# Kernel tuning notes

Measured on AMD Instinct MI355X. Metric: run time of the kernel, lower is better.

Reference implementation:

```python
import math
import jax
import jax.numpy as jnp
from jax import lax

D_MODEL = 1024
BATCH = 4
SEQ = 4096
DEPTH = 4

F32 = jnp.float32
GRID_W = 64
CTX_LEN = 256
N_MIXERS = 3
N_LAYERS_RWKV = (DEPTH + 2) // 3
N_LAYERS_NA = (DEPTH + 1) // 3
N_LAYERS_S5 = DEPTH // 3
D_INNER = D_MODEL
NORM_EPS = 1e-6

RWKV_HEAD_DIM = 64
RWKV_HEADS = D_INNER // RWKV_HEAD_DIM
RWKV_DECAY_LORA = 64
RWKV_ICLR_LORA = 64
RWKV_GN_EPS = 64e-5
RWKV_N_MIX = 6

NA_HEAD_DIM = 64
NA_HEADS = D_INNER // NA_HEAD_DIM
NA_KH_MAX = 8
NA_KW = 16

S5_GROUP = 16
S5_GROUPS = D_INNER // S5_GROUP
S5_STATE = 64
S5_DT_MIN = 1e-3
S5_DT_MAX = 1e-1


def _rms_norm(x, g):
    xf = x.astype(F32)
    y = xf * lax.rsqrt(jnp.mean(xf * xf, axis=-1, keepdims=True) + NORM_EPS)
    return (y * g.astype(F32)).astype(x.dtype)


def _head_rms(x, g):
    xf = x.astype(F32)
    y = xf * lax.rsqrt(jnp.mean(xf * xf, axis=-1, keepdims=True) + NORM_EPS)
    return (y * g.astype(F32)).astype(x.dtype)


def _head_l2norm(x, n_heads):
    xf = x.astype(F32).reshape(x.shape[:-1] + (n_heads, -1))
    n = jnp.sqrt(jnp.sum(xf * xf, axis=-1, keepdims=True))
    return (xf / jnp.maximum(n, 1e-12)).reshape(x.shape)


def _centred_shift(h):
    prev = jnp.pad(h[:, :-1], ((0, 0), (1, 0), (0, 0)))
    nxt = jnp.pad(h[:, 1:], ((0, 0), (0, 1), (0, 0)))
    return 0.5 * (prev + nxt)


def _seg_flip(a, n_ctx, axis):
    a_c, a_l = jnp.split(a, [n_ctx], axis=axis)
    return jnp.concatenate([jnp.flip(a_c, axis), jnp.flip(a_l, axis)], axis=axis)


def _rwkv7_step(state, inp):
    r, w, k, v, kk, a = inp
    sa = jnp.einsum("dbhvk,dbhk->dbhv", state, kk)
    state = (state * w[..., None, :] - sa[..., None] * (kk * a)[..., None, :]
             + v[..., None] * k[..., None, :])
    return state, jnp.einsum("dbhvk,dbhk->dbhv", state, r)


def _complex_affine_combine(e1, e2):
    a1r, a1i, b1r, b1i = e1
    a2r, a2i, b2r, b2i = e2
    return (a2r * a1r - a2i * a1i,
            a2r * a1i + a2i * a1r,
            a2r * b1r - a2i * b1i + b2r,
            a2r * b1i + a2i * b1r + b2i)


def _rwkv7_mixer(hc, hx, mu, w_rkvg, w0, w1, w2, a0, a1, a2, k_k, k_a, r_k,
                 ln_w, ln_b, w_out, need_ctx):
    dt = hx.dtype
    n_ctx = hc.shape[1]
    h = jnp.concatenate([hc, hx], axis=1)
    bsz, t_all, _ = h.shape
    xx = jnp.concatenate([_centred_shift(hc), _centred_shift(hx)], axis=1) - h
    xs = h[None] + xx[None] * mu[:, None, None, :]
    r, k, v, g = jnp.einsum("nbtd,nde->nbte", xs[:4], w_rkvg)
    dec_lora = jnp.einsum("sbtr,sre->sbte",
                          jnp.tanh(jnp.einsum("btd,sdr->sbtr", xs[4], w1)), w2)
    w_log = -jax.nn.softplus(-(w0[:, None, None, :] + dec_lora).astype(F32)) - 0.5
    decay = jnp.exp(-jnp.exp(w_log))
    iclr = jax.nn.sigmoid((a0[:, None, None, :] + jnp.einsum(
        "sbtr,sre->sbte", jnp.einsum("btd,sdr->sbtr", xs[5], a1), a2)).astype(F32))
    kk = _head_l2norm(k * k_k, RWKV_HEADS)
    k_dir = k.astype(F32)[None] * (1.0 + (iclr - 1.0) * k_a.astype(F32))

    def to_scan(a):
        a = jnp.stack([a[0], _seg_flip(a[1], n_ctx, 1)]).astype(F32)
        return a.reshape(2, bsz, t_all, RWKV_HEADS, RWKV_HEAD_DIM).transpose(2, 0, 1, 3, 4)

    def shared(a):
        return to_scan(jnp.stack([a, a]))

    s0 = jnp.zeros((2, bsz, RWKV_HEADS, RWKV_HEAD_DIM, RWKV_HEAD_DIM), F32)
    _, y = lax.scan(_rwkv7_step, s0, (shared(r), to_scan(decay), to_scan(k_dir),
                                      shared(v), shared(kk), to_scan(iclr)))
    y = y.transpose(1, 2, 0, 3, 4)
    y = y[0] + _seg_flip(y[1], n_ctx, 1)
    if not need_ctx:
        y, r, k, v, g = (a[:, n_ctx:] for a in (y, r, k, v, g))

    def heads(a):
        return a.astype(F32).reshape(a.shape[0], a.shape[1], RWKV_HEADS, RWKV_HEAD_DIM)

    mean = jnp.mean(y, axis=-1, keepdims=True)
    var = jnp.mean(jnp.square(y - mean), axis=-1, keepdims=True)
    yn = ((y - mean) * lax.rsqrt(var + RWKV_GN_EPS)
          * ln_w.astype(F32).reshape(RWKV_HEADS, RWKV_HEAD_DIM)
          + ln_b.astype(F32).reshape(RWKV_HEADS, RWKV_HEAD_DIM))
    bonus = jnp.sum(heads(r) * heads(k) * r_k.astype(F32), axis=-1, keepdims=True) * heads(v)
    o = (yn + bonus).reshape(bsz, -1, D_INNER) * jax.nn.silu(g.astype(F32))
    o = o.astype(dt) @ w_out
    if need_ctx:
        return o[:, :n_ctx], o[:, n_ctx:]
    return None, o


def _na_mixer(hc, hx, w_in, q_g, k_g, rpb, w_out, need_ctx):
    dt = hx.dtype
    bsz, n_lat, _ = hx.shape
    n_ctx = hc.shape[1]
    rows = n_lat // GRID_W
    kh = min(NA_KH_MAX, rows)
    n_nb = kh * NA_KW
    scale = NA_HEAD_DIM ** -0.5

    def project(h):
        q, k, v, z = jnp.split(h @ w_in, 4, axis=-1)
        split = lambda a: a.reshape(a.shape[0], a.shape[1], NA_HEADS, NA_HEAD_DIM)
        return _head_rms(split(q), q_g), _head_rms(split(k), k_g), split(v), z

    qc, kc, vc, zc = project(hc)
    qx, kx, vx, zx = project(hx)
    kc_h = kc.transpose(0, 2, 1, 3)
    vc_h = vc.transpose(0, 2, 1, 3)
    grid = lambda a: a.reshape(bsz, rows, GRID_W, NA_HEADS, NA_HEAD_DIM).transpose(0, 3, 1, 2, 4)
    qg, kg, vg = grid(qx), grid(kx), grid(vx)

    row_start = jnp.clip(jnp.arange(rows) - kh // 2, 0, rows - kh)
    cols = jnp.arange(GRID_W)
    col_idx = (jnp.clip(cols - NA_KW // 2, 0, GRID_W - NA_KW)[:, None]
               + jnp.arange(NA_KW)[None, :])
    rpb_cols = rpb[:, :, col_idx - cols[:, None] + NA_KW - 1].astype(F32)

    def row_block(i):
        r0 = row_start[i]
        qi = lax.dynamic_index_in_dim(qg, i, axis=2, keepdims=False)
        k_nb = lax.dynamic_slice_in_dim(kg, r0, kh, axis=2)[:, :, :, col_idx]
        v_nb = lax.dynamic_slice_in_dim(vg, r0, kh, axis=2)[:, :, :, col_idx]
        bias = jnp.take(rpb_cols, r0 + jnp.arange(kh) - i + NA_KH_MAX - 1,
                        axis=1).transpose(0, 2, 1, 3)
        s_nb = jnp.einsum("bhqd,bhrqcd->bhqrc", qi, k_nb).astype(F32) * scale + bias[None]
        s_ctx = jnp.einsum("bhqd,bhld->bhql", qi, kc_h).astype(F32) * scale
        p = jax.nn.softmax(jnp.concatenate(
            [s_nb.reshape(bsz, NA_HEADS, GRID_W, n_nb), s_ctx], axis=-1), axis=-1).astype(dt)
        p_nb = p[..., :n_nb].reshape(bsz, NA_HEADS, GRID_W, kh, NA_KW)
        return (jnp.einsum("bhqrc,bhrqcd->bhqd", p_nb, v_nb)
                + jnp.einsum("bhql,bhld->bhqd", p[..., n_nb:], vc_h))

    o_x = lax.map(row_block, jnp.arange(rows))
    o_x = o_x.transpose(1, 0, 3, 2, 4).reshape(bsz, n_lat, D_INNER)
    out_x = (o_x * jax.nn.silu(zx)) @ w_out
    if not need_ctx:
        return None, out_x
    qc_h = qc.transpose(0, 2, 1, 3)
    p_c = jax.nn.softmax(jnp.einsum("bhqd,bhkd->bhqk", qc_h, kc_h).astype(F32) * scale,
                         axis=-1).astype(dt)
    o_c = jnp.einsum("bhqk,bhkd->bhqd", p_c, vc_h).transpose(0, 2, 1, 3).reshape(bsz, n_ctx, D_INNER)
    return (o_c * jax.nn.silu(zc)) @ w_out, out_x


def _s5_mixer(hc, hx, w_in, lam_re, lam_im, log_dt, b_re, b_im, c_re, c_im, d_skip,
              w_glu, b_glu, w_out, need_ctx):
    dt = hx.dtype
    n_ctx = hc.shape[1]
    h = jnp.concatenate([hc, hx], axis=1)
    bsz, t_all, _ = h.shape
    u, z = jnp.split(h @ w_in, 2, axis=-1)
    u_t = jnp.swapaxes(u.astype(F32).reshape(bsz, t_all, S5_GROUPS, S5_GROUP), 0, 1)
    br, bi = b_re.astype(F32), b_im.astype(F32)
    cr, ci = c_re.astype(F32), c_im.astype(F32)
    y = jnp.zeros_like(u_t)
    for s in range(2):
        lr, li = lam_re[s].astype(F32), lam_im[s].astype(F32)
        step = jnp.exp(log_dt[s].astype(F32))[:, None]
        mag = jnp.exp(lr * step)
        ar, ai = mag * jnp.cos(li * step), mag * jnp.sin(li * step)
        den = lr * lr + li * li
        qr = ((ar - 1.0) * lr + ai * li) / den
        qi = (ai * lr - (ar - 1.0) * li) / den
        bbr = qr[..., None] * br - qi[..., None] * bi
        bbi = qr[..., None] * bi + qi[..., None] * br
        u_s = u_t if s == 0 else _seg_flip(u_t, n_ctx, 0)
        bu_r = jnp.einsum("gpc,tbgc->tbgp", bbr, u_s)
        bu_i = jnp.einsum("gpc,tbgc->tbgp", bbi, u_s)
        a_shape = (t_all, 1, S5_GROUPS, S5_STATE)
        _, _, xr, xi = lax.associative_scan(
            _complex_affine_combine,
            (jnp.broadcast_to(ar, a_shape), jnp.broadcast_to(ai, a_shape), bu_r, bu_i), axis=0)
        y_s = jnp.einsum("gcp,tbgp->tbgc", cr, xr) - jnp.einsum("gcp,tbgp->tbgc", ci, xi)
        y = y + (y_s if s == 0 else _seg_flip(y_s, n_ctx, 0))
    y = jnp.swapaxes(y, 0, 1).reshape(bsz, t_all, D_INNER) + d_skip.astype(F32) * u.astype(F32)
    if not need_ctx:
        y, z = y[:, n_ctx:], z[:, n_ctx:]
    y = jax.nn.gelu(y).astype(dt)
    y = y * jax.nn.sigmoid(y @ w_glu + b_glu)
    o = (y * jax.nn.silu(z)) @ w_out
    if need_ctx:
        return o[:, :n_ctx], o[:, n_ctx:]
    return None, o


def setup_inputs(seed: int = 0) -> dict:
    key = jax.random.key(seed)
    keys = iter(jax.random.split(key, 64))
    nrm = lambda shape, s: jax.random.normal(next(keys), shape, F32) * s
    D, E = D_MODEL, D_INNER
    na, nb, nc = N_LAYERS_RWKV, N_LAYERS_NA, N_LAYERS_S5
    inp = {}
    inp["x"] = nrm((BATCH, SEQ, D), 1.0)
    inp["c"] = nrm((BATCH, D), 1.0)
    inp["ctx"] = nrm((BATCH, CTX_LEN, D), 1.0)
    inp["c_ctx"] = nrm((D,), 1.0)
    inp["norm_g"] = 1.0 + nrm((DEPTH, D), 0.02)
    inp["w_mod"] = nrm((DEPTH, D, 3 * D), 0.5 * D ** -0.5)
    inp["b_mod"] = nrm((DEPTH, 3 * D), 0.02)
    inp["rwkv_mu"] = jax.random.uniform(next(keys), (na, RWKV_N_MIX, D), F32)
    inp["rwkv_w_rkvg"] = nrm((na, 4, D, E), D ** -0.5)
# ... rest of the reference not shown
```

## Files before the change

kernel.hip:

```cpp
#include <hip/hip_runtime.h>
#include <hip/hip_cooperative_groups.h>
#include <cstdio>
#include <cstdint>
namespace cg = cooperative_groups;

namespace pg8 {
#define PG8_LAS __attribute__((address_space(3)))
typedef unsigned short bf16_t;
typedef short bf16x8 __attribute__((ext_vector_type(8)));
typedef float f32x4 __attribute__((ext_vector_type(4)));
typedef unsigned u32x4 __attribute__((ext_vector_type(4)));
constexpr int BM = 256, BK = 64, HALF = 128, HTB = HALF * BK * 2  , STAGE_BYTES = 8 * HTB, NXCD = 8, WGM = 8;

__host__ __device__ __forceinline__ int lds_byte(int r, int c) { const int st = (r >> 4) * 2 + (c >> 5), rr = r & 15, cc = c & 31, ob = rr * 64 + cc * 2; return st * 1024 + (ob ^ (((ob >> 9) & 1) << 5)); }
__host__ __device__ __forceinline__ void stage_rc(int b, int& R, int& C) { const int st = b / 1024, sb = b % 1024, swz = sb ^ (((sb >> 9) & 1) << 5); R = (st >> 1) * 16 + swz / 64; C = (st & 1) * 32 + (swz % 64) / 2; }
__host__ __device__ __forceinline__ int perm32(int rho) { const int n = rho >> 4, i = rho & 15; return 8 * (i >> 2) + 4 * n + (i & 3); }

struct Unit { int pm, pn; };
struct Gemm { const bf16_t* A; const bf16_t* Bt; int M, N, K; };

struct ListOrder {
    int n, G, c, mode, nN;
    __device__ __forceinline__ bool next(int i, Unit& u) const {
        const int L = i * G + c; if (L >= n) return false;
// ... 109 lines not shown
            PG8_STAGE(PG8_SB(1, 1), b3 + hstep, voffB);
            PG8_WAIT_V(6); PG8_BAR; PG8_MMA(1, 1, At, B1); PG8_BAR;
            }
        }
        if constexpr (ALIGN_EPI) { if (wr == 0) PG8_BAR; }
        if constexpr (!Epi::AFTER_DRAIN) { E(acc, cur, wr, wc, fr, fq); S.done(cur); }
        if (!has_next) break;
#pragma unroll
        for (int a = 0; a < 2; ++a)
#pragma unroll
            for (int b = 0; b < 2; ++b)
#pragma unroll
                for (int m = 0; m < 4; ++m)
#pragma unroll
                    for (int n = 0; n < 2; ++n) acc[a][b][m][n] = (f32x4){0.f, 0.f, 0.f, 0.f};
        cur = nxt; cA = nA; cB = nB; ++ui;
        if constexpr (ALIGN_EPI) { if (wr == 1) PG8_BAR; }
    }
    PG8_WAIT_V(0);
    if constexpr (!ALIGN_EPI) { if (wr == 0) PG8_BAR; }
    PG8_BAR;
    if constexpr (Epi::AFTER_DRAIN) { E.fused(acc, cur, wr, wc, fr, fq, lds, wid, lane); S.done(cur); }
#undef PG8_SA
#undef PG8_SB
#undef PG8_STAGE
#undef PG8_LDA
#undef PG8_LDB
#undef PG8_MMA
#undef PG8_WAIT_V
#undef PG8_WAIT_L
#undef PG8_BAR
#undef PG8_SCHED
}
}

constexpr int NB = 4, SEQ = 4096, CTXL = 256, TB = SEQ + CTXL  , NT = NB * TB  , D = 1024, NMT = NT / 256  ;
constexpr int NWAVES = 8, NTHR = 512, GRID = 256;
constexpr size_t MiB = 1u << 20;
constexpr size_t OFF_MOD = 0, OFF_S5A = 256 * 1024, OFF_BAR = 512 * 1024, OFF_BB = 1 * MiB, OFF_L2T = 2 * MiB, OFF_CTX = 3 * MiB, OFF_WT = 7 * MiB, OFF_R0 = 18 * MiB, RSZ = 34 * MiB;
constexpr size_t WS_NEED = OFF_R0 + 7 * RSZ;
constexpr int LDS_BYTES = 147456;

typedef unsigned short bf16;
typedef float f32x4 __attribute__((ext_vector_type(4)));
typedef short bf16x8 __attribute__((ext_vector_type(8)));
typedef unsigned u32x4 __attribute__((ext_vector_type(4)));
typedef unsigned u32x2 __attribute__((ext_vector_type(2)));

__device__ __forceinline__ float bf2f(unsigned v) { return __builtin_bit_cast(float, v << 16); }
__device__ __forceinline__ unsigned f2bf(float f) { unsigned u = __builtin_bit_cast(unsigned, f); return (u + 0x7fffu + ((u >> 16) & 1u)) >> 16; }
__device__ __forceinline__ unsigned f2bf_hw(float f) { unsigned r; asm("v_cvt_pk_bf16_f32 %0, %1, %1" : "=v"(r) : "v"(f)); return r & 0xffffu; }
__device__ __forceinline__ unsigned pk2(float lo, float hi) { unsigned r; asm("v_cvt_pk_bf16_f32 %0, %1, %2" : "=v"(r) : "v"(lo), "v"(hi)); return r; }
__device__ __forceinline__ float lo_bf(unsigned w) { return __builtin_bit_cast(float, w << 16); }
__device__ __forceinline__ float hi_bf(unsigned w) { return __builtin_bit_cast(float, w & 0xffff0000u); }
__device__ __forceinline__ void store8(bf16* p, f32x4 a, f32x4 b) { u32x4 w; w.x = pk2(a.x, a.y); w.y = pk2(a.z, a.w); w.z = pk2(b.x, b.y); w.w = pk2(b.z, b.w); *(u32x4*)p = w; }
__device__ __forceinline__ float sigm(float x) { return __builtin_amdgcn_rcpf(1.f + __expf(-x)); }
__device__ __forceinline__ float tanh_fast(float x) { return 1.f - 2.f * __builtin_amdgcn_rcpf(1.f + __expf(2.f * x)); }
__device__ __forceinline__ float silu(float x) { return x * __builtin_amdgcn_rcpf(1.f + __expf(-x)); }
__device__ __forceinline__ unsigned cvt_pk_bf16(float lo, float hi) { unsigned r; asm("v_cvt_pk_bf16_f32 %0, %1, %2" : "=v"(r) : "v"(lo), "v"(hi)); return r; }
__device__ __forceinline__ bf16x8 pack8(const float (&f)[8]) { u32x4 h; h.x = pk2(f[0], f[1]); h.y = pk2(f[2], f[3]); h.z = pk2(f[4], f[5]); h.w = pk2(f[6], f[7]); return __builtin_bit_cast(bf16x8, h); }
__device__ __forceinline__ void split8(const float (&f)[8], bf16x8& hi, bf16x8& lo) {
    u32x4 h, l;
#pragma unroll
    for (int i = 0; i < 4; ++i) { const unsigned hw = cvt_pk_bf16(f[2 * i], f[2 * i + 1]); h[i] = hw; l[i] = cvt_pk_bf16(f[2 * i] - lo_bf(hw), f[2 * i + 1] - hi_bf(hw)); }
    hi = __builtin_bit_cast(bf16x8, h); lo = __builtin_bit_cast(bf16x8, l);
}
template <int CTRL> __device__ __forceinline__ float dppf(float x) { return __builtin_bit_cast(float, __builtin_amdgcn_update_dpp(0, __builtin_bit_cast(int, x), CTRL, 0xF, 0xF, false)); }
__device__ __forceinline__ float allred16(float x) { x += dppf<0x128>(x); x += dppf<0x124>(x); x += dppf<0x122>(x); x += dppf<0x121>(x); return x; }
__device__ __forceinline__ float wave_sum(float v) {
    v = allred16(v);
    const float s0 = __builtin_bit_cast(float, __builtin_amdgcn_readlane(__builtin_bit_cast(int, v), 0)), s1 = __builtin_bit_cast(float, __builtin_amdgcn_readlane(__builtin_bit_cast(int, v), 16));
    const float s2 = __builtin_bit_cast(float, __builtin_amdgcn_readlane(__builtin_bit_cast(int, v), 32)), s3 = __builtin_bit_cast(float, __builtin_amdgcn_readlane(__builtin_bit_cast(int, v), 48));
    return (s0 + s1) + (s2 + s3);
}
__device__ __forceinline__ int tokof(int s, int q) { return s == 0 ? q : (q < CTXL ? (CTXL - 1 - q) : (TB + CTXL - 1 - q)); }

struct Args { const float* in[38]; float* out; unsigned char* ws; int ph_lo, ph_hi; };

struct Fr {
    const Args* a; unsigned char* lds; unsigned char* ws; int tid, lane, wave, gw;
    __device__ __forceinline__ bf16* R(int i) const { return (bf16*)(ws + OFF_R0 + (size_t)i * RSZ); }
    __device__ __forceinline__ float* mod(int l) const { return (float*)(ws + OFF_MOD) + l * 5 * 3072; }
    __device__ __forceinline__ bf16* WT() const { return (bf16*)(ws + OFF_WT); }
    __device__ __forceinline__ float* ctxbuf() const { return (float*)(ws + OFF_CTX); }
};
__device__ __forceinline__ const float* xrow(const Fr& F, int l, int m) {
    const int b = m / TB, t = m - b * TB;
    if (t < CTXL) return (l == 0 ? F.a->in[2] : F.ctxbuf()) + (size_t)(b * CTXL + t) * D;
    return (l == 0 ? F.a->in[0] : F.a->out) + (size_t)(b * SEQ + t - CTXL) * D;
}

struct FRkv {
    bf16* o0; bf16* o1; bf16* lm;
    __device__ __forceinline__ void operator()(const pg8::Unit& u, int rl, int cl, f32x4 v0, f32x4 v1) const {
        const int nn = u.pm / NMT, pm = u.pm - nn * NMT; const size_t row = (size_t)pm * 256 + rl;
        if (nn < 2) { const int col = (u.pn - nn * 4) * 256 + cl; store8((nn ? o1 : o0) + row * D + col, v0, v1); }
        else if (cl < 128) {
            if (nn == 2) { v0.x = tanh_fast(v0.x); v0.y = tanh_fast(v0.y); v0.z = tanh_fast(v0.z); v0.w = tanh_fast(v0.w); v1.x = tanh_fast(v1.x); v1.y = tanh_fast(v1.y); v1.z = tanh_fast(v1.z); v1.w = tanh_fast(v1.w); }
            store8(lm + row * 256 + (nn - 2) * 128 + cl, v0, v1);
        }
    }
};
struct FResid {
    const float* xo; const float* co; float* xn; float* cn; const float* modl;
    __device__ __forceinline__ void operator()(const pg8::Unit& u, int rl, int cl, f32x4 v0, f32x4 v1) const {
        const int b = u.pm / 17, j = u.pm - 17 * b, col = u.pn * 256 + cl;
        const float* src; float* dst; const float* gate;
        if (j == 0) { const size_t off = (size_t)(b * CTXL + rl) * D + col; src = co + off; dst = cn + off; gate = modl + 4 * 3072 + 2048 + col; }
        else { const size_t off = (size_t)(b * SEQ + (j - 1) * 256 + rl) * D + col; src = xo + off; dst = xn + off; gate = modl + b * 3072 + 2048 + col; }
        const f32x4 a0 = *(const f32x4*)src, a1 = *(const f32x4*)(src + 4), g0 = *(const f32x4*)gate, g1 = *(const f32x4*)(gate + 4);
        *(f32x4*)dst = a0 + g0 * v0; *(f32x4*)(dst + 4) = a1 + g1 * v1;
    }
};
struct FNaIn {
    bf16* q; bf16* k; bf16* vt; bf16* z;
    __device__ __forceinline__ void operator()(const pg8::Unit& u, int rl, int cl, f32x4 v0, f32x4 v1) const {
        const int sel = u.pn >> 2, col = (u.pn & 3) * 256 + cl; const size_t row = (size_t)u.pm * 256 + rl;
        if (sel == 2) {
            const int b = u.pm / 17, t = (u.pm - 17 * b) * 256 + rl, head = col >> 6, d = col & 63;
            bf16* p = vt + ((size_t)(b * 16 + head) * 64 + d) * TB + t;
            const unsigned w0 = pk2(v0.x, v0.y), w1 = pk2(v0.z, v0.w), w2 = pk2(v1.x, v1.y), w3 = pk2(v1.z, v1.w);
            p[0] = (bf16)w0; p[TB] = (bf16)(w0 >> 16); p[2 * TB] = (bf16)w1; p[3 * TB] = (bf16)(w1 >> 16);
            p[4 * TB] = (bf16)w2; p[5 * TB] = (bf16)(w2 >> 16); p[6 * TB] = (bf16)w3; p[7 * TB] = (bf16)(w3 >> 16);
        } else { bf16* o = q + (size_t)sel * (RSZ / 2); store8(o + row * D + col, v0, v1); }
    }
};
struct FS5In {
    bf16* uo; bf16* z;
    __device__ __forceinline__ void operator()(const pg8::Unit& u, int rl, int cl, f32x4 v0, f32x4 v1) const {
        const size_t row = (size_t)u.pm * 256 + rl;
        if (u.pn < 4) store8(uo + row * D + u.pn * 256 + cl, v0, v1);
        else store8(z + row * D + (u.pn - 4) * 256 + cl, v0, v1);
    }
};
struct FGlu {
    const bf16* y; const bf16* z; const float* bias; bf16* o;
    __device__ __forceinline__ void operator()(const pg8::Unit& u, int rl, int cl, f32x4 v0, f32x4 v1) const {
        const int col = u.pn * 256 + cl; const size_t off = ((size_t)u.pm * 256 + rl) * D + col;
        const u32x4 yw = *(const u32x4*)(y + off), zw = *(const u32x4*)(z + off);
        const f32x4 b0 = *(const f32x4*)(bias + col), b1 = *(const f32x4*)(bias + col + 4);
        f32x4 r0, r1;
        r0.x = lo_bf(yw.x) * sigm(v0.x + b0.x) * silu(lo_bf(zw.x)); r0.y = hi_bf(yw.x) * sigm(v0.y + b0.y) * silu(hi_bf(zw.x));
        r0.z = lo_bf(yw.y) * sigm(v0.z + b0.z) * silu(lo_bf(zw.y)); r0.w = hi_bf(yw.y) * sigm(v0.w + b0.w) * silu(hi_bf(zw.y));
        r1.x = lo_bf(yw.z) * sigm(v1.x + b1.x) * silu(lo_bf(zw.z)); r1.y = hi_bf(yw.z) * sigm(v1.y + b1.y) * silu(hi_bf(zw.z));
        r1.z = lo_bf(yw.w) * sigm(v1.z + b1.z) * silu(lo_bf(zw.w)); r1.w = hi_bf(yw.w) * sigm(v1.w + b1.w) * silu(hi_bf(zw.w));
        store8(o + off, r0, r1);
    }
};

template <class F> __device__ __forceinline__ void run_gemm(const Fr& Fm, const bf16* A, const bf16* Bt, int K, int nunits, int mode, int nN, const F& f) {
    pg8::Gemm g{A, Bt, 0, 0, K}; const int bx = (int)blockIdx.x, cxcd = (gridDim.x == 256) ? (bx & 7) * 32 + (bx >> 3) : bx;
    pg8::ListOrder S{nunits, (int)gridDim.x, cxcd, mode, nN}; pg8::EpiT<F> E{f};
    pg8::gemm_phase<pg8::EpiT<F>, pg8::ListOrder, true, true>((PG8_LAS unsigned char*)Fm.lds, g, S, E);
}

__device__ __forceinline__ void transpose_item(const float* W, int K, int N, bf16* WT, int row_off, float* scr, int item, int lane) {
    const int nblk = N / 32, kb = item / nblk, nb = item % nblk, k0 = 64 * kb, n0 = 32 * nb;
    f32x4 v[8];
#pragma unroll
    for (int i = 0; i < 8; ++i) v[i] = *(const f32x4*)(W + (size_t)(k0 + 8 * i + (lane >> 3)) * N + n0 + 4 * (lane & 7));
#pragma unroll
    for (int i = 0; i < 8; ++i) { float* d = scr + (8 * i + (lane >> 3)) * 33 + 4 * (lane & 7); d[0] = v[i].x; d[1] = v[i].y; d[2] = v[i].z; d[3] = v[i].w; }
    asm volatile("s_waitcnt lgkmcnt(0)" ::: "memory");
    const int c = lane & 7;
#pragma unroll
    for (int j = 0; j < 4; ++j) { const int n = (lane >> 3) + 8 * j; const float* s = scr + (8 * c) * 33 + n;
        u32x4 o; o.x = pk2(s[0 * 33], s[1 * 33]); o.y = pk2(s[2 * 33], s[3 * 33]); o.z = pk2(s[4 * 33], s[5 * 33]); o.w = pk2(s[6 * 33], s[7 * 33]);
        *(u32x4*)(WT + (size_t)(row_off + n0 + n) * K + k0 + 8 * c) = o; }
    asm volatile("s_waitcnt lgkmcnt(0)" ::: "memory");
}
__device__ __forceinline__ void conv_mat(const Fr& F, const float* W, int K, int N, bf16* WT, int row_off) {
    float* scr = (float*)(F.lds + F.wave * 16384);
    const int nitems = (K / 64) * (N / 32);
    for (int it = F.gw; it < nitems; it += GRID * NWAVES) transpose_item(W, K, N, WT, row_off, scr, it, F.lane);
}
__device__ __forceinline__ void conv_rwkv(const Fr& F, int j) {
    const float* rkvg = F.a->in[8] + (size_t)j * 4 * D * D;
    conv_mat(F, rkvg, D, D, F.WT(), 0); conv_mat(F, rkvg + (size_t)D * D, D, D, F.WT(), 1024);
    conv_mat(F, rkvg + (size_t)2 * D * D, D, D, F.WT(), 2560); conv_mat(F, rkvg + (size_t)3 * D * D, D, D, F.WT(), 3584);
    for (int s = 0; s < 2; ++s) {
        conv_mat(F, F.a->in[10] + (size_t)(j * 2 + s) * D * 64, D, 64, F.WT(), 2048 + 64 * s);
        conv_mat(F, F.a->in[13] + (size_t)(j * 2 + s) * D * 64, D, 64, F.WT(), 2304 + 64 * s);
        conv_mat(F, F.a->in[11] + (size_t)(j * 2 + s) * 64 * D, 64, D, (bf16*)(F.ws + OFF_L2T) + (size_t)s * D * 64, 0);
        conv_mat(F, F.a->in[14] + (size_t)(j * 2 + s) * 64 * D, 64, D, (bf16*)(F.ws + OFF_L2T) + (size_t)(2 + s) * D * 64, 0);
    }
    conv_mat(F, F.a->in[20] + (size_t)j * D * D, D, D, F.WT(), 4608);
}

__device__ __forceinline__ void phase_mod(const Fr& F) {
    float* sc = (float*)F.lds;
    float* red = sc + 5120;
    for (int i = F.tid; i < 5120; i += NTHR) { const int j = i >> 10, k = i & 1023; const float v = j < 4 ? F.a->in[1][j * D + k] : F.a->in[3][k]; sc[i] = silu(v); }
    __syncthreads();
    for (int task = blockIdx.x; task < 192; task += gridDim.x) {
        const int l = task / 48, n0 = (task - l * 48) * 64;
        const float* wm = F.a->in[5] + (size_t)l * D * 3072 + n0 + F.lane;
        float acc[5] = {0.f, 0.f, 0.f, 0.f, 0.f};
#pragma unroll 16
        for (int kk = 0; kk < 128; ++kk) { const int k = F.wave * 128 + kk; const float w = wm[(size_t)k * 3072];
#pragma unroll
            for (int j = 0; j < 5; ++j) acc[j] += sc[j * 1024 + k] * w; }
#pragma unroll
        for (int j = 0; j < 5; ++j) red[(F.wave * 5 + j) * 64 + F.lane] = acc[j];
        __syncthreads();
        if (F.tid < 320) { const int j = F.tid >> 6, ln = F.tid & 63; float s = F.a->in[6][l * 3072 + n0 + ln];
            for (int w = 0; w < 8; ++w) s += red[(w * 5 + j) * 64 + ln];
            F.mod(l)[j * 3072 + n0 + ln] = s; }
        __syncthreads();
    }
}

template <int NR> __device__ __forceinline__ void load_rows(const Fr& F, int l, int m0, int mlo, int mhi, f32x4 (&h)[NR][4]) {
#pragma unroll
    for (int r = 0; r < NR; ++r) {
        const int m = m0 + r; const bool valid = m >= mlo && m < mhi;
        const f32x4* xr = (const f32x4*)xrow(F, l, valid ? m : mlo) + F.lane;
#pragma unroll
        for (int j = 0; j < 4; ++j) h[r][j] = valid ? xr[64 * j] : (f32x4){0.f, 0.f, 0.f, 0.f};
    }
}
template <int NR> __device__ __forceinline__ void norm_rows(const Fr& F, int l, int m0, f32x4 (&h)[NR][4]) {
    const int b = m0 / TB, t = m0 - b * TB; const float* md = F.mod(l) + (t < CTXL ? 4 : b) * 3072;
    f32x4 gs[4], sh[4];
#pragma unroll
    for (int j = 0; j < 4; ++j) { const f32x4 g = ((const f32x4*)(F.a->in[4] + l * D) + F.lane)[64 * j], sc = ((const f32x4*)(md + 1024) + F.lane)[64 * j]; gs[j] = g * (sc + 1.f); sh[j] = ((const f32x4*)md + F.lane)[64 * j]; }
    float ss[NR];
#pragma unroll
    for (int r = 0; r < NR; ++r) { ss[r] = 0.f;
#pragma unroll
        for (int j = 0; j < 4; ++j) ss[r] += (h[r][j].x * h[r][j].x + h[r][j].y * h[r][j].y) + (h[r][j].z * h[r][j].z + h[r][j].w * h[r][j].w); }
#pragma unroll
    for (int r = 0; r < NR; ++r) { const float rstd = 1.f / sqrtf(wave_sum(ss[r]) * (1.f / D) + 1e-6f);
#pragma unroll
        for (int j = 0; j < 4; ++j) h[r][j] = (h[r][j] * rstd) * gs[j] + sh[j]; }
}
__device__ __forceinline__ void store_row_bf16(bf16* orow, int lane, const f32x4 (&v)[4]) {
    u32x2* o = (u32x2*)orow + lane;
#pragma unroll
    for (int j = 0; j < 4; ++j) { u32x2 w; w.x = pk2(v[j].x, v[j].y); w.y = pk2(v[j].z, v[j].w); o[64 * j] = w; }
}
__device__ __forceinline__ void phase_norm_plain(const Fr& F, int l) {
    for (int run = F.gw; run < NT / 4; run += GRID * NWAVES) {
        const int m0 = run * 4; f32x4 h[4][4];
        load_rows<4>(F, l, m0, 0, NT, h); norm_rows<4>(F, l, m0, h);
#pragma unroll
        for (int r = 0; r < 4; ++r) store_row_bf16(F.R(0) + (size_t)(m0 + r) * D, F.lane, h[r]);
    }
}
__device__ __forceinline__ void phase_norm_mix(const Fr& F, int l, int jr, int nmix, int n0, int n1, int n2, int n3) {
    const int nidx[4] = {n0, n1, n2, n3};
    for (int run = F.gw; run < NT / 4; run += GRID * NWAVES) {
        const int m0 = run * 4, b = m0 / TB, t0 = m0 - b * TB, seg_lo = b * TB + (t0 < CTXL ? 0 : CTXL), seg_hi = b * TB + (t0 < CTXL ? CTXL : TB);
        f32x4 h[6][4];
        load_rows<6>(F, l, m0 - 1, seg_lo, seg_hi, h); norm_rows<6>(F, l, m0, h);
        if (m0 - 1 < seg_lo) {
#pragma unroll
            for (int j = 0; j < 4; ++j) h[0][j] = (f32x4){0.f, 0.f, 0.f, 0.f}; }
        if (m0 + 4 >= seg_hi) {
#pragma unroll
            for (int j = 0; j < 4; ++j) h[5][j] = (f32x4){0.f, 0.f, 0.f, 0.f}; }
#pragma unroll
        for (int q = 0; q < 4; ++q) if (q < nmix) {
            f32x4 mu[4];
#pragma unroll
            for (int j = 0; j < 4; ++j) mu[j] = ((const f32x4*)(F.a->in[7] + (size_t)(jr * 6 + nidx[q]) * D) + F.lane)[64 * j];
#pragma unroll
            for (int r = 0; r < 4; ++r) { f32x4 o[4];
#pragma unroll
                for (int j = 0; j < 4; ++j) o[j] = h[r + 1][j] + ((h[r][j] + h[r + 2][j]) * 0.5f - h[r + 1][j]) * mu[j];
// ... 387 lines not shown
#pragma unroll
        for (int k = 0; k < 4; ++k) { const float x = y[k]; y[k] = 0.5f * x * (1.f + tanh_fast(0.7978845608f * (x + 0.044715f * x * x * x))); }
        u32x2 o; o.x = pk2(y[0], y[1]); o.y = pk2(y[2], y[3]); *(u32x2*)(F.R(0) + e) = o;
    }
}

#define LAS __attribute__((address_space(3)))
#define XB_TMO      128
#define XB_XCNT(j)  (256  + 64 * (j))
#define XB_XSUB(j)  (1280 + 64 * (j))
#define XB_XGEN(j)  (2304 + 64 * (j))
#define XB_TOP      3328
#define XB_TOPGEN   3392
#define XCD_BAR_WORDS 3456
#define XB_SPIN_CAP (1u << 18)

__device__ __forceinline__ unsigned xb_ld(unsigned* p)              { return __hip_atomic_load(p, __ATOMIC_RELAXED, __HIP_MEMORY_SCOPE_AGENT); }
__device__ __forceinline__ unsigned xb_add(unsigned* p, unsigned v) { return __hip_atomic_fetch_add(p, v, __ATOMIC_RELAXED, __HIP_MEMORY_SCOPE_AGENT); }
__device__ __forceinline__ unsigned xb_xcc_id() { return (unsigned)__builtin_amdgcn_s_getreg((3 << 11) | 20) & 0xFu; }
#define XB_SPIN(cond, bar) do { unsigned _sp = 0; while (cond) { __builtin_amdgcn_s_sleep(1); \
    if ((++_sp & 255u) == 0u) { if (xb_ld(&(bar)[XB_TMO])) break; if (_sp > XB_SPIN_CAP) { atomicAdd(&(bar)[XB_TMO], 1u); break; } } } } while (0)

struct XcdBarrier {
    unsigned* bar; unsigned x;
    volatile LAS unsigned* st;
};

__device__ __forceinline__ XcdBarrier xcd_barrier_post(unsigned* bar, volatile LAS unsigned* st) {
    XcdBarrier b; b.bar = bar; b.x = xb_xcc_id(); b.st = st;
    if (threadIdx.x == 0) (void)xb_add(&bar[XB_XCNT(b.x)], 1u);
    return b;
}
__device__ __forceinline__ void xcd_barrier_complete(unsigned* bar, unsigned x, unsigned& nloc, unsigned& nx) {
    const unsigned G = gridDim.x * gridDim.y * gridDim.z;
    unsigned sum, cnt, mine, sp = 0u;
    for (;;) {
        sum = 0u; cnt = 0u; mine = 0u;
#pragma unroll
        for (unsigned j = 0; j < 16; ++j) { const unsigned c = xb_ld(&bar[XB_XCNT(j)]); sum += c; cnt += (c > 0u) ? 1u : 0u; mine = (j == x) ? c : mine; }
        if (sum == G) break;
        __builtin_amdgcn_s_sleep(1);
        if ((++sp & 255u) == 0u) { if (xb_ld(&bar[XB_TMO])) break; if (sp > XB_SPIN_CAP) { atomicAdd(&bar[XB_TMO], 1u); break; } }
    }
    nloc = mine > 0u ? mine : 1u; nx = cnt > 0u ? cnt : 1u;
}

__device__ __forceinline__ void xcd_barrier(const XcdBarrier& b) {
    asm volatile("s_waitcnt vmcnt(0)" ::: "memory");
    __syncthreads();
    if (threadIdx.x == 0) {
        unsigned* bar = b.bar;
        __builtin_amdgcn_s_waitcnt(0);
        unsigned nloc = b.st[0], nx = b.st[1];
        if (nloc == 0u) { xcd_barrier_complete(bar, b.x, nloc, nx); b.st[0] = nloc; b.st[1] = nx; }
        const unsigned old = xb_add(&bar[XB_XSUB(b.x)], 1u);
        const unsigned gen = old / nloc;
        if (old + 1u == (gen + 1u) * nloc) {
            __builtin_amdgcn_fence(__ATOMIC_RELEASE, "agent");
            asm volatile("s_waitcnt vmcnt(0)" ::: "memory");
            const unsigned og = xb_add(&bar[XB_TOP], 1u);
            const unsigned tg = og / nx;
            if (og + 1u == (tg + 1u) * nx) xb_add(&bar[XB_TOPGEN], 1u);
            else XB_SPIN(xb_ld(&bar[XB_TOPGEN]) == tg, bar);
            __builtin_amdgcn_fence(__ATOMIC_ACQUIRE, "agent");
            xb_add(&bar[XB_XGEN(b.x)], 1u);
            asm volatile("s_waitcnt vmcnt(0)" ::: "memory");
        } else {
            XB_SPIN(xb_ld(&bar[XB_XGEN(b.x)]) == gen, bar);
            __builtin_amdgcn_fence(__ATOMIC_ACQUIRE, "agent");
            asm volatile("s_waitcnt vmcnt(0)" ::: "memory");
        }
    }
    __syncthreads();
}

constexpr int NPHASE = 28;
#ifndef PROBE_MASK
#define PROBE_MASK 0
#endif
__device__ __forceinline__ void phase_na_qknorm_dummy(const Fr& F) {}

#define PH(k) if (args.ph_lo <= (k) && (k) < args.ph_hi)
#define SEAM(k) if (args.ph_lo <= (k) && (k) + 1 < args.ph_hi) { if ((k) == 0) grid.sync(); else { xcd_barrier(bar); if (PROBE_MASK & 32) { xcd_barrier(bar); xcd_barrier(bar); } } }
#define RWKV_LAYER(P0, L, JR, XO, CO, OUTN, OUTMODE) \
    PH(P0 + 0) { if (L == 3) conv_rwkv(F, 1); phase_norm_mix(F, L, JR, 4, 0, 1, 4, 5); } SEAM(P0 + 0); \
    if (PROBE_MASK & 8) { phase_norm_mix(F, L, JR, 4, 0, 1, 4, 5); xcd_barrier(bar); } \
    PH(P0 + 1) { run_gemm(F, F.R(0), F.WT(), D, 680, 1, 0, FRkv{F.R(4), F.R(5), F.R(6)}); } SEAM(P0 + 1); \
    if (PROBE_MASK & 16) { run_gemm(F, F.R(0), F.WT(), D, 680, 1, 0, FRkv{F.R(4), F.R(5), F.R(6)}); xcd_barrier(bar); } \
    PH(P0 + 2) { phase_norm_mix(F, L, JR, 2, 2, 3, 0, 0); } SEAM(P0 + 2); \
    PH(P0 + 3) { run_gemm(F, F.R(0), F.WT() + (size_t)2560 * D, D, 544, 2, 0, FRkv{F.R(2), F.R(3), nullptr}); } SEAM(P0 + 3); \
    PH(P0 + 4) { phase_rwkv_scan(F, JR); } SEAM(P0 + 4); \
    if (PROBE_MASK & 1) { phase_rwkv_scan(F, JR); xcd_barrier(bar); } \
    PH(P0 + 5) { phase_rwkv_post(F, JR); } SEAM(P0 + 5); \
    PH(P0 + 6) { run_gemm(F, F.R(0), F.WT() + (size_t)4608 * D, D, OUTN, OUTMODE, 4, FResid{XO, CO, args.out, F.ctxbuf(), F.mod(L)}); } SEAM(P0 + 6);
__global__ void __launch_bounds__(NTHR) fwd_kernel(Args args) {
    extern __shared__ __attribute__((aligned(16))) unsigned char lds[];
    cg::grid_group grid = cg::this_grid();
    Fr F; F.a = &args; F.lds = lds; F.ws = args.ws; F.tid = threadIdx.x; F.lane = F.tid & 63; F.wave = __builtin_amdgcn_readfirstlane(F.tid >> 6); F.gw = blockIdx.x * NWAVES + F.wave;
    volatile LAS unsigned* bst = (volatile LAS unsigned*)((LAS unsigned char*)lds + 131072 + 1024);
    if (F.tid < 2) bst[F.tid] = 0u;
    __syncthreads();
    XcdBarrier bar = xcd_barrier_post((unsigned*)(args.ws + OFF_BAR), bst);
    PH(0) { phase_mod(F); conv_rwkv(F, 0); phase_s5_params(F); } SEAM(0);
    RWKV_LAYER(1, 0, 0, args.in[0], args.in[2], 272, 0)
    PH(8) { conv_mat(F, args.in[21], D, 4 * D, F.WT(), 0); conv_mat(F, args.in[25], D, D, F.WT(), 4096); phase_norm_plain(F, 1); } SEAM(8);
    PH(9) { run_gemm(F, F.R(0), F.WT(), D, 1088, 0, 16, FNaIn{F.R(1), F.R(2), F.R(3), F.R(4)}); } SEAM(9);
    PH(11) { phase_na_attn(F); } SEAM(11);
    if (PROBE_MASK & 4) { phase_na_attn(F); xcd_barrier(bar); }
    PH(12) { run_gemm(F, F.R(5), F.WT() + (size_t)4096 * D, D, 272, 0, 4, FResid{args.out, F.ctxbuf(), args.out, F.ctxbuf(), F.mod(1)}); } SEAM(12);
    PH(13) { conv_mat(F, args.in[26], D, 2 * D, F.WT(), 0); conv_mat(F, args.in[35], D, D, F.WT(), 2048); conv_mat(F, args.in[37], D, D, F.WT(), 3072); phase_norm_plain(F, 2); } SEAM(13);
    PH(14) { run_gemm(F, F.R(0), F.WT(), D, 544, 0, 8, FS5In{F.R(1), F.R(3)}); } SEAM(14);
    PH(15) { phase_s5_scan<false>(F); } SEAM(15);
    PH(16) { phase_s5_carry(F); } SEAM(16);
    PH(17) { phase_s5_scan<true>(F); } SEAM(17);
    if (PROBE_MASK & 2) { phase_s5_scan<false>(F); grid.sync(); phase_s5_carry(F); grid.sync(); phase_s5_scan<true>(F); xcd_barrier(bar); }
    PH(18) { phase_s5_combine(F); } SEAM(18);
    PH(19) { run_gemm(F, F.R(0), F.WT() + (size_t)2048 * D, D, 272, 0, 4, FGlu{F.R(0), F.R(3), args.in[36], F.R(4)}); } SEAM(19);
    PH(20) { run_gemm(F, F.R(4), F.WT() + (size_t)3072 * D, D, 272, 0, 4, FResid{args.out, F.ctxbuf(), args.out, F.ctxbuf(), F.mod(2)}); } SEAM(20);
    RWKV_LAYER(21, 3, 1, args.out, F.ctxbuf(), 256, 3)
}

#ifndef MULTI_LAUNCH
#define MULTI_LAUNCH 0
#endif
extern "C" void kernel_launch(void* const* d_in, const int* in_sizes, int n_in, void* d_out, int out_size, void* d_ws, size_t ws_size, hipStream_t stream) {
    static int ready = 0;
    if (ready == 0) {
        ready = -1;
        if (n_in != 38 || ws_size < WS_NEED || out_size != NB * SEQ * D) { fprintf(stderr, "kernel_launch: unexpected problem (n_in %d ws %zu out %d)\n", n_in, ws_size, out_size); return; }
        if (hipFuncSetAttribute((const void*)fwd_kernel, hipFuncAttributeMaxDynamicSharedMemorySize, LDS_BYTES) != hipSuccess) { fprintf(stderr, "kernel_launch: hipFuncSetAttribute failed\n"); return; }
        int dev = 0, cus = 0, per_cu = 0;
        hipGetDevice(&dev); hipDeviceGetAttribute(&cus, hipDeviceAttributeMultiprocessorCount, dev);
        hipOccupancyMaxActiveBlocksPerMultiprocessor(&per_cu, (const void*)fwd_kernel, NTHR, LDS_BYTES);
        if (cus * per_cu < GRID) { fprintf(stderr, "kernel_launch: grid of %d not resident (%d CUs x %d)\n", GRID, cus, per_cu); return; }
        ready = 1;
    }
    if (ready < 0) return;
    if (hipMemsetAsync((char*)d_ws + OFF_BAR, 0, XCD_BAR_WORDS * 4, stream) != hipSuccess) { fprintf(stderr, "kernel_launch: memset failed\n"); return; }
    Args a{};
    for (int i = 0; i < 38; ++i) a.in[i] = (const float*)d_in[i];
    a.out = (float*)d_out; a.ws = (unsigned char*)d_ws;
#if MULTI_LAUNCH
    for (int ph = 0; ph < NPHASE; ++ph) { a.ph_lo = ph; a.ph_hi = ph + 1; hipLaunchKernelGGL(fwd_kernel, dim3(GRID), dim3(NTHR), LDS_BYTES, stream, a); }
#else
    a.ph_lo = 0; a.ph_hi = NPHASE;
    void* kargs[] = {&a};
    hipError_t e = hipLaunchCooperativeKernel((const void*)fwd_kernel, dim3(GRID), dim3(NTHR), kargs, LDS_BYTES, stream);
    if (e != hipSuccess) fprintf(stderr, "cooperative launch failed: %s\n", hipGetErrorString(e));
#endif
}
```

Baseline: 3.351 ms.

## Double-buffer transposed weights and overlap next layer's conversion with output GEMM

Weight fp32-to-bf16 transpose for the next layer now goes into an alternate workspace buffer and runs inside the preceding output-GEMM phase. It is restricted to a subset of workgroups (those with remapped index at least 16), so that conversion overlaps GEMM tail work instead of occupying its own serialized phase before the norm. This removes conversion work from the critical path of the norm phases. It costs extra workspace and relies on the GEMM tiles leaving some workgroups idle. It also risks load imbalance if the convert-assigned workgroups also carry GEMM tiles.

```diff
diff --git a/kernel.hip b/kernel.hip
--- a/kernel.hip
+++ b/kernel.hip
@@ -215,6 +215,7 @@
     __device__ __forceinline__ bf16* R(int i) const { return (bf16*)(ws + OFF_R0 + (size_t)i * RSZ); }
     __device__ __forceinline__ float* mod(int l) const { return (float*)(ws + OFF_MOD) + l * 5 * 3072; }
     __device__ __forceinline__ bf16* WT() const { return (bf16*)(ws + OFF_WT); }
+    __device__ __forceinline__ bf16* WTb(int l) const { return (l & 1) ? (bf16*)(ws + OFF_R0 + 6 * RSZ + 20 * MiB) : (bf16*)(ws + OFF_WT); }
     __device__ __forceinline__ float* ctxbuf() const { return (float*)(ws + OFF_CTX); }
 };
 __device__ __forceinline__ const float* xrow(const Fr& F, int l, int m) {
@@ -302,22 +303,24 @@
         *(u32x4*)(WT + (size_t)(row_off + n0 + n) * K + k0 + 8 * c) = o; }
     asm volatile("s_waitcnt lgkmcnt(0)" ::: "memory");
 }
-__device__ __forceinline__ void conv_mat(const Fr& F, const float* W, int K, int N, bf16* WT, int row_off) {
+__device__ __forceinline__ void conv_mat(const Fr& F, const float* W, int K, int N, bf16* WT, int row_off, int w0 = -2, int nw = GRID * NWAVES) {
+    if (w0 == -2) w0 = F.gw;
+    if (w0 < 0) return;
     float* scr = (float*)(F.lds + F.wave * 16384);
     const int nitems = (K / 64) * (N / 32);
-    for (int it = F.gw; it < nitems; it += GRID * NWAVES) transpose_item(W, K, N, WT, row_off, scr, it, F.lane);
-}
-__device__ __forceinline__ void conv_rwkv(const Fr& F, int j) {
+    for (int it = w0; it < nitems; it += nw) transpose_item(W, K, N, WT, row_off, scr, it, F.lane);
+}
+__device__ __forceinline__ void conv_rwkv(const Fr& F, int j, bf16* wt, int w0 = -2, int nw = GRID * NWAVES) {
     const float* rkvg = F.a->in[8] + (size_t)j * 4 * D * D;
-    conv_mat(F, rkvg, D, D, F.WT(), 0); conv_mat(F, rkvg + (size_t)D * D, D, D, F.WT(), 1024);
-    conv_mat(F, rkvg + (size_t)2 * D * D, D, D, F.WT(), 2560); conv_mat(F, rkvg + (size_t)3 * D * D, D, D, F.WT(), 3584);
+    conv_mat(F, rkvg, D, D, wt, 0, w0, nw); conv_mat(F, rkvg + (size_t)D * D, D, D, wt, 1024, w0, nw);
+    conv_mat(F, rkvg + (size_t)2 * D * D, D, D, wt, 2560, w0, nw); conv_mat(F, rkvg + (size_t)3 * D * D, D, D, wt, 3584, w0, nw);
     for (int s = 0; s < 2; ++s) {
-        conv_mat(F, F.a->in[10] + (size_t)(j * 2 + s) * D * 64, D, 64, F.WT(), 2048 + 64 * s);
-        conv_mat(F, F.a->in[13] + (size_t)(j * 2 + s) * D * 64, D, 64, F.WT(), 2304 + 64 * s);
-        conv_mat(F, F.a->in[11] + (size_t)(j * 2 + s) * 64 * D, 64, D, (bf16*)(F.ws + OFF_L2T) + (size_t)s * D * 64, 0);
-        conv_mat(F, F.a->in[14] + (size_t)(j * 2 + s) * 64 * D, 64, D, (bf16*)(F.ws + OFF_L2T) + (size_t)(2 + s) * D * 64, 0);
-    }
-    conv_mat(F, F.a->in[20] + (size_t)j * D * D, D, D, F.WT(), 4608);
+        conv_mat(F, F.a->in[10] + (size_t)(j * 2 + s) * D * 64, D, 64, wt, 2048 + 64 * s, w0, nw);
+        conv_mat(F, F.a->in[13] + (size_t)(j * 2 + s) * D * 64, D, 64, wt, 2304 + 64 * s, w0, nw);
+        conv_mat(F, F.a->in[11] + (size_t)(j * 2 + s) * 64 * D, 64, D, (bf16*)(F.ws + OFF_L2T) + (size_t)s * D * 64, 0, w0, nw);
+        conv_mat(F, F.a->in[14] + (size_t)(j * 2 + s) * 64 * D, 64, D, (bf16*)(F.ws + OFF_L2T) + (size_t)(2 + s) * D * 64, 0, w0, nw);
+    }
+    conv_mat(F, F.a->in[20] + (size_t)j * D * D, D, D, wt, 4608, w0, nw);
 }
 
 __device__ __forceinline__ void phase_mod(const Fr& F) {
@@ -871,17 +874,17 @@
 
 #define PH(k) if (args.ph_lo <= (k) && (k) < args.ph_hi)
 #define SEAM(k) if (args.ph_lo <= (k) && (k) + 1 < args.ph_hi) { if ((k) == 0) grid.sync(); else { xcd_barrier(bar); if (PROBE_MASK & 32) { xcd_barrier(bar); xcd_barrier(bar); } } }
-#define RWKV_LAYER(P0, L, JR, XO, CO, OUTN, OUTMODE) \
-    PH(P0 + 0) { if (L == 3) conv_rwkv(F, 1); phase_norm_mix(F, L, JR, 4, 0, 1, 4, 5); } SEAM(P0 + 0); \
+#define RWKV_LAYER(P0, L, JR, XO, CO, OUTN, OUTMODE, NEXTCONV) \
+    PH(P0 + 0) { phase_norm_mix(F, L, JR, 4, 0, 1, 4, 5); } SEAM(P0 + 0); \
     if (PROBE_MASK & 8) { phase_norm_mix(F, L, JR, 4, 0, 1, 4, 5); xcd_barrier(bar); } \
-    PH(P0 + 1) { run_gemm(F, F.R(0), F.WT(), D, 680, 1, 0, FRkv{F.R(4), F.R(5), F.R(6)}); } SEAM(P0 + 1); \
-    if (PROBE_MASK & 16) { run_gemm(F, F.R(0), F.WT(), D, 680, 1, 0, FRkv{F.R(4), F.R(5), F.R(6)}); xcd_barrier(bar); } \
+    PH(P0 + 1) { run_gemm(F, F.R(0), F.WTb(L), D, 680, 1, 0, FRkv{F.R(4), F.R(5), F.R(6)}); } SEAM(P0 + 1); \
+    if (PROBE_MASK & 16) { run_gemm(F, F.R(0), F.WTb(L), D, 680, 1, 0, FRkv{F.R(4), F.R(5), F.R(6)}); xcd_barrier(bar); } \
     PH(P0 + 2) { phase_norm_mix(F, L, JR, 2, 2, 3, 0, 0); } SEAM(P0 + 2); \
-    PH(P0 + 3) { run_gemm(F, F.R(0), F.WT() + (size_t)2560 * D, D, 544, 2, 0, FRkv{F.R(2), F.R(3), nullptr}); } SEAM(P0 + 3); \
+    PH(P0 + 3) { run_gemm(F, F.R(0), F.WTb(L) + (size_t)2560 * D, D, 544, 2, 0, FRkv{F.R(2), F.R(3), nullptr}); } SEAM(P0 + 3); \
     PH(P0 + 4) { phase_rwkv_scan(F, JR); } SEAM(P0 + 4); \
     if (PROBE_MASK & 1) { phase_rwkv_scan(F, JR); xcd_barrier(bar); } \
     PH(P0 + 5) { phase_rwkv_post(F, JR); } SEAM(P0 + 5); \
-    PH(P0 + 6) { run_gemm(F, F.R(0), F.WT() + (size_t)4608 * D, D, OUTN, OUTMODE, 4, FResid{XO, CO, args.out, F.ctxbuf(), F.mod(L)}); } SEAM(P0 + 6);
+    PH(P0 + 6) { run_gemm(F, F.R(0), F.WTb(L) + (size_t)4608 * D, D, OUTN, OUTMODE, 4, FResid{XO, CO, args.out, F.ctxbuf(), F.mod(L)}); NEXTCONV; } SEAM(P0 + 6);
 __global__ void __launch_bounds__(NTHR) fwd_kernel(Args args) {
     extern __shared__ __attribute__((aligned(16))) unsigned char lds[];
     cg::grid_group grid = cg::this_grid();
@@ -890,23 +893,25 @@
     if (F.tid < 2) bst[F.tid] = 0u;
     __syncthreads();
     XcdBarrier bar = xcd_barrier_post((unsigned*)(args.ws + OFF_BAR), bst);
-    PH(0) { phase_mod(F); conv_rwkv(F, 0); phase_s5_params(F); } SEAM(0);
-    RWKV_LAYER(1, 0, 0, args.in[0], args.in[2], 272, 0)
-    PH(8) { conv_mat(F, args.in[21], D, 4 * D, F.WT(), 0); conv_mat(F, args.in[25], D, D, F.WT(), 4096); phase_norm_plain(F, 1); } SEAM(8);
-    PH(9) { run_gemm(F, F.R(0), F.WT(), D, 1088, 0, 16, FNaIn{F.R(1), F.R(2), F.R(3), F.R(4)}); } SEAM(9);
+    const int cx_ = ((int)blockIdx.x & 7) * 32 + ((int)blockIdx.x >> 3), iw0 = cx_ >= 16 ? (cx_ - 16) * NWAVES + F.wave : -1, inw = 240 * NWAVES;
+    PH(0) { phase_mod(F); conv_rwkv(F, 0, F.WTb(0)); phase_s5_params(F); } SEAM(0);
+    RWKV_LAYER(1, 0, 0, args.in[0], args.in[2], 272, 0, (conv_mat(F, args.in[21], D, 4 * D, F.WTb(1), 0, iw0, inw), conv_mat(F, args.in[25], D, D, F.WTb(1), 4096, iw0, inw)))
+    PH(8) { phase_norm_plain(F, 1); } SEAM(8);
+    PH(9) { run_gemm(F, F.R(0), F.WTb(1), D, 1088, 0, 16, FNaIn{F.R(1), F.R(2), F.R(3), F.R(4)}); } SEAM(9);
     PH(11) { phase_na_attn(F); } SEAM(11);
     if (PROBE_MASK & 4) { phase_na_attn(F); xcd_barrier(bar); }
-    PH(12) { run_gemm(F, F.R(5), F.WT() + (size_t)4096 * D, D, 272, 0, 4, FResid{args.out, F.ctxbuf(), args.out, F.ctxbuf(), F.mod(1)}); } SEAM(12);
-    PH(13) { conv_mat(F, args.in[26], D, 2 * D, F.WT(), 0); conv_mat(F, args.in[35], D, D, F.WT(), 2048); conv_mat(F, args.in[37], D, D, F.WT(), 3072); phase_norm_plain(F, 2); } SEAM(13);
-    PH(14) { run_gemm(F, F.R(0), F.WT(), D, 544, 0, 8, FS5In{F.R(1), F.R(3)}); } SEAM(14);
+    PH(12) { run_gemm(F, F.R(5), F.WTb(1) + (size_t)4096 * D, D, 272, 0, 4, FResid{args.out, F.ctxbuf(), args.out, F.ctxbuf(), F.mod(1)});
+             conv_mat(F, args.in[26], D, 2 * D, F.WTb(2), 0, iw0, inw); conv_mat(F, args.in[35], D, D, F.WTb(2), 2048, iw0, inw); conv_mat(F, args.in[37], D, D, F.WTb(2), 3072, iw0, inw); } SEAM(12);
+    PH(13) { phase_norm_plain(F, 2); } SEAM(13);
+    PH(14) { run_gemm(F, F.R(0), F.WTb(2), D, 544, 0, 8, FS5In{F.R(1), F.R(3)}); } SEAM(14);
     PH(15) { phase_s5_scan<false>(F); } SEAM(15);
     PH(16) { phase_s5_carry(F); } SEAM(16);
     PH(17) { phase_s5_scan<true>(F); } SEAM(17);
     if (PROBE_MASK & 2) { phase_s5_scan<false>(F); grid.sync(); phase_s5_carry(F); grid.sync(); phase_s5_scan<true>(F); xcd_barrier(bar); }
     PH(18) { phase_s5_combine(F); } SEAM(18);
-    PH(19) { run_gemm(F, F.R(0), F.WT() + (size_t)2048 * D, D, 272, 0, 4, FGlu{F.R(0), F.R(3), args.in[36], F.R(4)}); } SEAM(19);
-    PH(20) { run_gemm(F, F.R(4), F.WT() + (size_t)3072 * D, D, 272, 0, 4, FResid{args.out, F.ctxbuf(), args.out, F.ctxbuf(), F.mod(2)}); } SEAM(20);
-    RWKV_LAYER(21, 3, 1, args.out, F.ctxbuf(), 256, 3)
+    PH(19) { run_gemm(F, F.R(0), F.WTb(2) + (size_t)2048 * D, D, 272, 0, 4, FGlu{F.R(0), F.R(3), args.in[36], F.R(4)}); } SEAM(19);
+    PH(20) { run_gemm(F, F.R(4), F.WTb(2) + (size_t)3072 * D, D, 272, 0, 4, FResid{args.out, F.ctxbuf(), args.out, F.ctxbuf(), F.mod(2)}); conv_rwkv(F, 1, F.WTb(3), iw0, inw); } SEAM(20);
+    RWKV_LAYER(21, 3, 1, args.out, F.ctxbuf(), 256, 3, (void)0)
 }
 
 #ifndef MULTI_LAUNCH
```

Result: no change. 3.303 ms (-1.4%).
